# Kernel tuning notes

Hardware: AMD Instinct MI355X
Metric: run time of the kernel (lower is better)

The kernel has to match this reference:

```python
"""One inference step of a hybrid diffusion / flow-matching backbone (DEPTH layers, shared weights).

Each layer (pre-RMSNorm, adaLN shift/scale/gate from SiLU(cond) through a per-layer linear map):
  h = RMSNorm(x) * (1 + scale1) + shift1
  one combined input projection h @ w_in, columns split into
    HGRN2 head group (8 heads, key dim 128, value dim 128): q, i, f_fwd, f_bwd, g
    short-conv channel group (1024 channels): B, C, u
  HGRN2 (bidirectional): f = lb + (1-lb)*sigmoid(z_dir), k = 1 - f,
    S_t = diag(f_t) S_{t-1} + k_t i_t^T, o_t = S_t^T silu(q_t), chunkwise form,
    forward + backward directions summed, per-head RMSNorm, output gate silu(g)
  short conv: B * conv3(C * u), centred depthwise width-3 convolution
  concat(head groups) @ w_out, x += gate1 * mix
  x += gate2 * relu(RMSNorm(x)*(1+scale2)+shift2 @ w_mlp1)^2 @ w_mlp2
Final RMSNorm on both streams.

Context tokens (group i) are modulated by c_ctx and read only context tokens; latent
tokens (group ii) start each HGRN2 direction from the cached final context state of that
direction; the short conv treats context and latent as separate sequences. On the
latent grid (GRID_W columns, ROWS = n_tokens // GRID_W) the conv runs along rows in even
layers and along columns in odd layers.

Inputs:
  x_prompt  (BATCH, SEQ, D_MODEL)          context tokens of new requests
  x_sample  (DEC_BATCH, DEC_SEQ, D_MODEL)  noisy latent tokens
  state_hgrn (DEC_BATCH, DEPTH, 2, HG_HEADS, HG_DK, HG_DV) cached final context states
             for PAST_LEN context tokens (direction 0 = forward, 1 = backward)
  c (DEC_BATCH, D_MODEL), c_ctx (D_MODEL,), then weights.
Returns the tuple:
  y_prompt       (BATCH, SEQ, D_MODEL)
  y_sample       (DEC_BATCH, DEC_SEQ, D_MODEL)
  new_state_hgrn (BATCH, DEPTH, 2, HG_HEADS, HG_DK, HG_DV)
"""
import jax
import jax.numpy as jnp
from jax import lax

D_MODEL = 2048
BATCH = 16
SEQ = 256
DEPTH = 2
DEC_BATCH = 2
DEC_SEQ = 4096

GRID_W = 64
HG_HEADS = 8
HG_DK = 128
HG_DV = 128
HG_WIDTH = HG_HEADS * HG_DK
CV_WIDTH = D_MODEL - HG_HEADS * HG_DV
CONV_W = 3
CHUNK = 32
D_FF = 4 * D_MODEL
N_MOD = 6
IN_COLS = 5 * HG_WIDTH + 3 * CV_WIDTH
EPS = 1e-6


def rmsnorm(x, g):
    xf = x.astype(jnp.float32)
    y = xf * lax.rsqrt(jnp.mean(xf * xf, axis=-1, keepdims=True) + EPS)
    return (y * g.astype(jnp.float32)).astype(x.dtype)


def layer_lower_bounds(lower_bounds):
    p = jax.nn.softmax(lower_bounds.astype(jnp.float32), axis=0)
    return jnp.cumsum(p, axis=0) - p[0:1]


def hgrn2_log_forget(z, lb):
    return jax.nn.log_sigmoid(z) + jnp.log1p(lb * jnp.exp(-z))


def hgrn2_chunk_scan(q, k, v, logf, s0):
    bsz, seqlen = q.shape[0], q.shape[1]
    n_chunks = seqlen // CHUNK

    def to_chunks(a):
        return a.reshape(bsz, n_chunks, CHUNK, a.shape[2], a.shape[3]).transpose(1, 0, 3, 2, 4)

    qc, kc, vc, fc = to_chunks(q), to_chunks(k), to_chunks(v), to_chunks(logf)
    lower = jnp.tril(jnp.ones((CHUNK, CHUNK), dtype=bool))[:, :, None]

    def step(state, inp):
        qn, kn, vn, fn = inp
        b = jnp.cumsum(fn, axis=2)
        diff = b[:, :, :, None, :] - b[:, :, None, :, :]
        decay = jnp.where(lower, jnp.exp(jnp.where(lower, diff, 0.0)), 0.0)
        scores = jnp.einsum('bhtsd,bhsd->bhts', decay * qn[:, :, :, None, :], kn)
        out = (jnp.einsum('bhts,bhsv->bhtv', scores, vn)
               + jnp.einsum('bhtd,bhdv->bhtv', qn * jnp.exp(b), state))
        b_last = b[:, :, -1:, :]
        state = (jnp.exp(b_last[:, :, 0, :])[..., None] * state
                 + jnp.einsum('bhsd,bhsv->bhdv', kn * jnp.exp(b_last - b), vn))
        return state, out

    s_final, out = lax.scan(step, s0, (qc, kc, vc, fc))
    out = out.transpose(1, 0, 3, 2, 4).reshape(bsz, seqlen, HG_HEADS, HG_DV)
    return out, s_final


def hgrn2_bidirectional(q, v, z_f, z_b, lb, s0_f, s0_b):
    lb_f = lb[0].reshape(HG_HEADS, HG_DK)
    lb_b = lb[1].reshape(HG_HEADS, HG_DK)
    logf_f = hgrn2_log_forget(z_f, lb_f)
    o_f, s_f = hgrn2_chunk_scan(q, -jnp.expm1(logf_f), v, logf_f, s0_f)
    flip = lambda a: jnp.flip(a, axis=1)
    logf_b = flip(hgrn2_log_forget(z_b, lb_b))
    o_b, s_b = hgrn2_chunk_scan(flip(q), -jnp.expm1(logf_b), flip(v), logf_b, s0_b)
    return o_f + flip(o_b), s_f, s_b


def centred_conv3(u, w, axis):
    n = u.shape[axis]
    pad_cfg = [(0, 0)] * u.ndim
    pad_cfg[axis] = (1, 1)
    p = jnp.pad(u, pad_cfg)
    sl = lambda s: lax.slice_in_dim(p, s, s + n, axis=axis)
    return w[0] * sl(0) + w[1] * sl(1) + w[2] * sl(2)


def trunk_layer(x, mod, s0_f, s0_b, grid, norm1_g, norm2_g, w_in, lb, hg_norm_g,
                conv_w, w_out, w_mlp1, w_mlp2):
    bsz, seqlen, _ = x.shape
    shift1, scale1, gate1, shift2, scale2, gate2 = jnp.split(mod, N_MOD, axis=-1)
    h = rmsnorm(x, norm1_g) * (1 + scale1) + shift1
    proj = h @ w_in
    cuts = [HG_WIDTH, 2 * HG_WIDTH, 3 * HG_WIDTH, 4 * HG_WIDTH, 5 * HG_WIDTH,
            5 * HG_WIDTH + CV_WIDTH, 5 * HG_WIDTH + 2 * CV_WIDTH]
    q, iv, z_f, z_b, g_out, cv_b, cv_c, cv_u = jnp.split(proj, cuts, axis=-1)

    heads = lambda a: a.reshape(bsz, seqlen, HG_HEADS, -1).astype(jnp.float32)
    o, s_f, s_b = hgrn2_bidirectional(jax.nn.silu(heads(q)), heads(iv), heads(z_f), heads(z_b),
                                      lb, s0_f, s0_b)
    o = rmsnorm(o, hg_norm_g.reshape(HG_HEADS, HG_DV)).reshape(bsz, seqlen, HG_HEADS * HG_DV)
    o = o.astype(x.dtype) * jax.nn.silu(g_out)

    u = cv_c * cv_u
    if grid is None:
        conv = centred_conv3(u, conv_w, 1)
    else:
        rows, axis = grid
        conv = centred_conv3(u.reshape(bsz, rows, GRID_W, CV_WIDTH), conv_w, axis)
        conv = conv.reshape(bsz, seqlen, CV_WIDTH)
    y_conv = cv_b * conv

    mix = jnp.concatenate([o, y_conv], axis=-1) @ w_out
    x = x + gate1 * mix
    h2 = rmsnorm(x, norm2_g) * (1 + scale2) + shift2
    x = x + gate2 * (jnp.square(jax.nn.relu(h2 @ w_mlp1)) @ w_mlp2)
    return x, s_f, s_b


def setup_inputs(seed: int = 0) -> dict:
    key = jax.random.key(seed)
    ks = jax.random.split(key, 18)
    nrm = lambda k, shape, s: jax.random.normal(k, shape, jnp.float32) * s
    d_sc = D_MODEL ** -0.5
    return {
        'x_prompt': nrm(ks[0], (BATCH, SEQ, D_MODEL), 1.0),
        'x_sample': nrm(ks[1], (DEC_BATCH, DEC_SEQ, D_MODEL), 1.0),
        'state_hgrn': nrm(ks[2], (DEC_BATCH, DEPTH, 2, HG_HEADS, HG_DK, HG_DV), 0.5),
        'c': nrm(ks[3], (DEC_BATCH, D_MODEL), 1.0),
        'c_ctx': nrm(ks[4], (D_MODEL,), 1.0),
        'norm1_g': 1.0 + nrm(ks[5], (DEPTH, D_MODEL), 0.05),
        'norm2_g': 1.0 + nrm(ks[6], (DEPTH, D_MODEL), 0.05),
        'w_ada': nrm(ks[7], (DEPTH, D_MODEL, N_MOD * D_MODEL), 0.5 * d_sc),
        'b_ada': nrm(ks[8], (DEPTH, N_MOD * D_MODEL), 0.02),
        'w_in': nrm(ks[9], (DEPTH, D_MODEL, IN_COLS), d_sc),
        'lower_bounds': nrm(ks[10], (DEPTH, 2, HG_WIDTH), 0.5),
        'hg_norm_g': 1.0 + nrm(ks[11], (DEPTH, HG_HEADS * HG_DV), 0.05),
        'conv_w': nrm(ks[12], (DEPTH, CONV_W, CV_WIDTH), CONV_W ** -0.5),
        'w_out': nrm(ks[13], (DEPTH, D_MODEL, D_MODEL), d_sc),
        'w_mlp1': nrm(ks[14], (DEPTH, D_MODEL, D_FF), d_sc),
        'w_mlp2': nrm(ks[15], (DEPTH, D_FF, D_MODEL), D_FF ** -0.5),
        'final_g': 1.0 + nrm(ks[16], (D_MODEL,), 0.05),
    }


def reference(x_prompt, x_sample, state_hgrn, c, c_ctx, norm1_g, norm2_g, w_ada, b_ada, w_in,
              lower_bounds, hg_norm_g, conv_w, w_out, w_mlp1, w_mlp2, final_g):
    lbs = layer_lower_bounds(lower_bounds)
    rows = x_sample.shape[1] // GRID_W
    zero_state = jnp.zeros((x_prompt.shape[0], HG_HEADS, HG_DK, HG_DV), jnp.float32)
    xp, xs = x_prompt, x_sample
    new_states = []
    for l in range(DEPTH):
        weights = (norm1_g[l], norm2_g[l], w_in[l], lbs[l], hg_norm_g[l], conv_w[l],
                   w_out[l], w_mlp1[l], w_mlp2[l])
        mod_ctx = (jax.nn.silu(c_ctx) @ w_ada[l] + b_ada[l])[None, None, :]
        mod_lat = (jax.nn.silu(c) @ w_ada[l] + b_ada[l])[:, None, :]
        xp, s_f, s_b = trunk_layer(xp, mod_ctx, zero_state, zero_state, None, *weights)
        new_states.append(jnp.stack([s_f, s_b], axis=1))
        cache_l = state_hgrn[:, l].astype(jnp.float32)
        conv_axis = 2 if l % 2 == 0 else 1
        xs, _, _ = trunk_layer(xs, mod_lat, cache_l[:, 0], cache_l[:, 1], (rows, conv_axis), *weights)
    new_state_hgrn = jnp.stack(new_states, axis=1).astype(x_prompt.dtype)
    y_prompt = rmsnorm(xp, final_g)
    y_sample = rmsnorm(xs, final_g)
    return (y_prompt, y_sample, new_state_hgrn)
```

## Files before the change

kernel.hip:

```cpp
#include <hip/hip_runtime.h>
#include <hip/hip_cooperative_groups.h>
#include <cstdio>
namespace cg = cooperative_groups;

#ifndef REP_GBIG
#define REP_GBIG 1
#endif
#ifndef REP_HG
#define REP_HG 1
#endif
#ifndef REP_MISC
#define REP_MISC 1
#endif
#ifndef REP_PRO
#define REP_PRO 1
#endif
#ifndef REP_CB
#define REP_CB 1
#endif
#ifndef REP_H1
#define REP_H1 1
#endif
#ifndef MK_SINGLE
#define MK_SINGLE 1
// ... 79 lines not shown
        const bool half = (r == 0) ? (i == 0) : (i == 1);
        const int tau = 3 * q + (half ? 1 : (r == 0 ? 0 : 2));
        const int wg_split = x * (nwg >> 3) + tau;
        const int Ls = i * G + c; int ws = Ls < nwg ? Ls : 0; { const int qq = nwg / NXCD, rr = nwg % NXCD, xcd = ws % NXCD, off = ws / NXCD; ws = (xcd < rr ? xcd * (qq + 1) : rr * (qq + 1) + (xcd - rr) * qq) + off; }
        const int wgid = split ? wg_split : ws;
        const bool ok = split ? (i < 2) : (Ls < nwg);
        u.kt0 = (split && half && r == 1) ? (nt >> 1) : 0; u.nkt = (split && half) ? (nt >> 1) : nt; u.mode = (split && half) ? (r == 0 ? 1 : 2) : 0; u.slot = x * (G >> 4) + q;
        const int nig = WGM * nN, gid = wgid / nig, fm = gid * WGM, gsz = (nM - fm) < WGM ? (nM - fm) : WGM;
        u.pm = fm + ((wgid % nig) % gsz); u.pn = (wgid % nig) / gsz; return ok;
    }
};

template <int ACT  > struct EpiBf16 {
    static constexpr bool PERM = true;
    bf16_t* O; int ldc;
    __device__ __forceinline__ void operator()(const f32x4 (&acc)[2][2][4][2], const Unit& u, int wr, int wc, int fr, int fq) const {
        const int row0 = u.pm * BM + wr * 64 + fr; const int col0 = u.pn * BM + wc * 32 + 8 * fq;
        if (ACT == 0 && u.pn >= 24) {
            const int colq = 6144 + (u.pn - 24) * HALF + wc * 32 + 8 * fq;
#pragma unroll
            for (int ai = 0; ai < 2; ++ai)
#pragma unroll
                for (int m = 0; m < 4; ++m) { const f32x4 v0 = acc[ai][0][m][0] * acc[ai][1][m][0], v1 = acc[ai][0][m][1] * acc[ai][1][m][1];
                    u32x4 w; w.x = cvt_pk_bf16(v0[0], v0[1]); w.y = cvt_pk_bf16(v0[2], v0[3]); w.z = cvt_pk_bf16(v1[0], v1[1]); w.w = cvt_pk_bf16(v1[2], v1[3]);
                    *(u32x4*)(O + (size_t)(row0 + ai * HALF + m * 16) * ldc + colq) = w; }
            return;
        }
#pragma unroll
        for (int ai = 0; ai < 2; ++ai)
#pragma unroll
            for (int m = 0; m < 4; ++m) { bf16_t* rowp = O + (size_t)(row0 + ai * HALF + m * 16) * ldc + col0;
#pragma unroll
                for (int bj = 0; bj < 2; ++bj) { f32x4 v0 = acc[ai][bj][m][0], v1 = acc[ai][bj][m][1];
                    if (ACT == 0) { if (u.pn < 4) {
#pragma unroll
                        for (int j = 0; j < 4; ++j) { v0[j] = v0[j] * __builtin_amdgcn_rcpf(1.0f + __builtin_amdgcn_exp2f(v0[j] * -1.44269504f)); v1[j] = v1[j] * __builtin_amdgcn_rcpf(1.0f + __builtin_amdgcn_exp2f(v1[j] * -1.44269504f)); } } }
                    if (ACT == 1) {
#pragma unroll
                        for (int j = 0; j < 4; ++j) { const float a = fmaxf(v0[j], 0.f), b = fmaxf(v1[j], 0.f); v0[j] = a * a; v1[j] = b * b; } }
                    u32x4 w; w.x = cvt_pk_bf16(v0[0], v0[1]); w.y = cvt_pk_bf16(v0[2], v0[3]); w.z = cvt_pk_bf16(v1[0], v1[1]); w.w = cvt_pk_bf16(v1[2], v1[3]);
                    *(u32x4*)(rowp + bj * HALF) = w; } }
    }
};
struct EpiRes {
    static constexpr bool PERM = true;
    const float* xp; const float* xs; const bf16_t* xin; bf16_t* xout; const float* mod; int gate_off; int layer0;
    __device__ __forceinline__ void operator()(const f32x4 (&acc)[2][2][4][2], const Unit& u, int wr, int wc, int fr, int fq) const {
        const int grp = u.pm < 16 ? 0 : (u.pm < 32 ? 1 : 2);
        const float* gate = mod + grp * MODW + gate_off;
        const float* base = u.pm < 16 ? xp + (size_t)u.pm * BM * DM : xs + (size_t)(u.pm - 16) * BM * DM;
        const bf16_t* baseb = xin + (size_t)u.pm * BM * DM;
        bf16_t* out = xout + (size_t)u.pm * BM * DM;
        const int row0 = wr * 64 + fr, col0 = u.pn * BM + wc * 32 + 8 * fq;
        f32x4 gv[2][2];
#pragma unroll
        for (int bj = 0; bj < 2; ++bj)
#pragma unroll
            for (int n = 0; n < 2; ++n) gv[bj][n] = *(const f32x4*)(gate + col0 + bj * HALF + 4 * n);
#pragma unroll
        for (int ai = 0; ai < 2; ++ai)
#pragma unroll
            for (int m = 0; m < 4; ++m) { const size_t off = (size_t)(row0 + ai * HALF + m * 16) * DM + col0;
#pragma unroll
                for (int bj = 0; bj < 2; ++bj) {
                    f32x4 b0, b1;
                    if (layer0) { b0 = *(const f32x4*)(base + off + bj * HALF); b1 = *(const f32x4*)(base + off + bj * HALF + 4); }
                    else { float t8[8]; unpack8(*(const u32x4*)(baseb + off + bj * HALF), t8); b0 = (f32x4){t8[0], t8[1], t8[2], t8[3]}; b1 = (f32x4){t8[4], t8[5], t8[6], t8[7]}; }
// ... 181 lines not shown
    const int its = bal ? (light ? NGEMV * 8 : (256 - NGEMV) * 8) : G * 8;
    const int ite = bal ? (light ? NGEMV * 8 * XL : NIT) : NIT;
    for (int it = it0; it < ite; it += its) transpose_dispatch(a, 0, it, scr, lane);
}
__device__ __forceinline__ void side_transposes(CArgs& a, LAS unsigned char* lds, int lo, int hi, int wave, int lane, int G) {
    const int first = G >> 1; if ((int)blockIdx.x < first) return;
    LAS float* scr = (LAS float*)(lds + wave * 16384);
    for (int it = lo + ((int)blockIdx.x - first) * 8 + wave; it < hi; it += (G - first) * 8) transpose_dispatch(a, it / TI_L, it % TI_L, scr, lane);
}
__device__ __forceinline__ void finmod_phase(CArgs& a, int tid, int G) {
    const float* modp = (const float*)(a.ws + WS_MODP); float* mod = (float*)(a.ws + WS_MOD); const float* b_ada = a.in[I_BADA];
    for (int i = blockIdx.x * 512 + tid; i < 2 * 3 * MODW; i += G * 512) {
        const int l = i / (3 * MODW), r = i % (3 * MODW), g = r / MODW, c = r % MODW;
        float s = b_ada[l * MODW + c];
#pragma unroll
        for (int ks = 0; ks < KS_ADA; ++ks) s += modp[(size_t)((l * KS_ADA + ks) * 3 + g) * MODW + c];
        mod[i] = s;
    }
}

__device__ __forceinline__ const float* xrow_ptr(CArgs& a, int row) {
    return row < NCTX ? a.in[I_XP] + (size_t)row * DM : a.in[I_XS] + (size_t)(row - NCTX) * DM;
}
__device__ __forceinline__ void normmod_phase(CArgs& a, int layer0, const float* __restrict__ gvec, const float* __restrict__ mod, int sh_off, int sc_off, int wave, int lane, int G) {
    bf16_t* hb = (bf16_t*)(a.ws + WS_HB);
    const int gw = blockIdx.x * 8 + wave, NGW = G * 8;
    const int R = ((NTOK + NGW - 1) / NGW + 1) & ~1, rbeg = gw * R, rend = (rbeg + R < NTOK) ? rbeg + R : NTOK;
    int cur_grp = -1; f32x4 A[8], B[8];
    {
        for (int row = rbeg; row < rend; row += 2) {
            const int grp = row / NCTX;
            if (grp != cur_grp) { cur_grp = grp;
#pragma unroll
                for (int j = 0; j < 8; ++j) { const int col = (lane + 64 * (j >> 1)) * 8 + 4 * (j & 1); const f32x4 g4 = *(const f32x4*)(gvec + col), s4 = *(const f32x4*)(mod + grp * MODW + sc_off + col);
                    A[j] = g4 * (s4 + 1.0f); B[j] = *(const f32x4*)(mod + grp * MODW + sh_off + col); } }
            const bool has2 = row + 1 < rend; const int row2 = has2 ? row + 1 : row;
            f32x4 v[8], w2[8]; float ss = 0.f, ss2 = 0.f;
            if (layer0) { const float* s0 = xrow_ptr(a, row); const float* s1 = xrow_ptr(a, row2);
#pragma unroll
                for (int j = 0; j < 8; ++j) { const int col = (lane + 64 * (j >> 1)) * 8 + 4 * (j & 1); v[j] = *(const f32x4*)(s0 + col); w2[j] = *(const f32x4*)(s1 + col); } }
            else { const bf16_t* s0 = (const bf16_t*)(a.ws + WS_XRES) + (size_t)row * DM; const bf16_t* s1 = (const bf16_t*)(a.ws + WS_XRES) + (size_t)row2 * DM;
                u32x4 r0[4], r1[4];
#pragma unroll
                for (int jj = 0; jj < 4; ++jj) { r0[jj] = *(const u32x4*)(s0 + (lane + 64 * jj) * 8); r1[jj] = *(const u32x4*)(s1 + (lane + 64 * jj) * 8); }
#pragma unroll
                for (int jj = 0; jj < 4; ++jj) { float t0[8], t1[8]; unpack8(r0[jj], t0); unpack8(r1[jj], t1);
                    v[2 * jj] = (f32x4){t0[0], t0[1], t0[2], t0[3]}; v[2 * jj + 1] = (f32x4){t0[4], t0[5], t0[6], t0[7]};
                    w2[2 * jj] = (f32x4){t1[0], t1[1], t1[2], t1[3]}; w2[2 * jj + 1] = (f32x4){t1[4], t1[5], t1[6], t1[7]}; } }
#pragma unroll
            for (int j = 0; j < 8; ++j) { ss += (v[j].x * v[j].x + v[j].y * v[j].y) + (v[j].z * v[j].z + v[j].w * v[j].w); ss2 += (w2[j].x * w2[j].x + w2[j].y * w2[j].y) + (w2[j].z * w2[j].z + w2[j].w * w2[j].w); }
            const float rstd = rsqrtf(wave_sum(ss) * (1.0f / DM) + EPS), rstd2 = rsqrtf(wave_sum(ss2) * (1.0f / DM) + EPS);
#pragma unroll
            for (int jj = 0; jj < 4; ++jj) { const f32x4 y0 = v[2 * jj] * rstd * A[2 * jj] + B[2 * jj], y1 = v[2 * jj + 1] * rstd * A[2 * jj + 1] + B[2 * jj + 1];
                *(u32x4*)(hb + (size_t)row * DM + (lane + 64 * jj) * 8) = (u32x4){cvt_pk_bf16(y0.x, y0.y), cvt_pk_bf16(y0.z, y0.w), cvt_pk_bf16(y1.x, y1.y), cvt_pk_bf16(y1.z, y1.w)}; }
            if (has2) {
#pragma unroll
                for (int jj = 0; jj < 4; ++jj) { const f32x4 y0 = w2[2 * jj] * rstd2 * A[2 * jj] + B[2 * jj], y1 = w2[2 * jj + 1] * rstd2 * A[2 * jj + 1] + B[2 * jj + 1];
                    *(u32x4*)(hb + (size_t)row2 * DM + (lane + 64 * jj) * 8) = (u32x4){cvt_pk_bf16(y0.x, y0.y), cvt_pk_bf16(y0.z, y0.w), cvt_pk_bf16(y1.x, y1.y), cvt_pk_bf16(y1.z, y1.w)}; } }
        }
    }
}
__device__ __forceinline__ void final_phase(CArgs& a, int wave, int lane, int G) {
    const float* gvec = a.in[I_FING]; const bf16_t* xres = (const bf16_t*)(a.ws + WS_XRES);
    const int gw = blockIdx.x * 8 + wave, NGW = G * 8;
    f32x4 A[8];
#pragma unroll
    for (int j = 0; j < 8; ++j) A[j] = *(const f32x4*)(gvec + (lane + 64 * (j >> 1)) * 8 + 4 * (j & 1));
    for (int row = gw; row < NTOK; row += 3 * NGW) {
        int rr[3]; bool ok[3];
#pragma unroll
        for (int k = 0; k < 3; ++k) { ok[k] = row + k * NGW < NTOK; rr[k] = ok[k] ? row + k * NGW : row; }
        u32x4 r[3][4];
#pragma unroll
        for (int k = 0; k < 3; ++k)
#pragma unroll
            for (int jj = 0; jj < 4; ++jj) r[k][jj] = *(const u32x4*)(xres + (size_t)rr[k] * DM + (lane + 64 * jj) * 8);
#pragma unroll
        for (int k = 0; k < 3; ++k) {
            f32x4 v[8]; float ss = 0.f;
#pragma unroll
            for (int jj = 0; jj < 4; ++jj) { float t8[8]; unpack8(r[k][jj], t8); v[2 * jj] = (f32x4){t8[0], t8[1], t8[2], t8[3]}; v[2 * jj + 1] = (f32x4){t8[4], t8[5], t8[6], t8[7]}; }
#pragma unroll
            for (int j = 0; j < 8; ++j) ss += (v[j].x * v[j].x + v[j].y * v[j].y) + (v[j].z * v[j].z + v[j].w * v[j].w);
            const float rstd = rsqrtf(wave_sum(ss) * (1.0f / DM) + EPS);
            if (ok[k]) {
#pragma unroll
                for (int j = 0; j < 8; ++j) *(f32x4*)(a.out + (size_t)rr[k] * DM + (lane + 64 * (j >> 1)) * 8 + 4 * (j & 1)) = v[j] * rstd * A[j]; }
        }
    }
}

constexpr int H_LF = 0, H_SQ = 16384, H_KK = 32768, H_QT = 49152, H_KT = 57856, H_KPT = 66560, H_VT = 76800  , H_PM = 97280, H_DD = 99840, H_OT = 100352  , H_LB = 117248  ;
constexpr int QS = 136;
constexpr int TS = 40;
constexpr int OTS = 132;
constexpr int VRS = 132;

__device__ __forceinline__ void hgrn_phase(CArgs& a, LAS unsigned char* lds, int l, int pass, int tid, int wave, int lane, int G) {
    const bf16_t* __restrict__ proj = (const bf16_t*)(a.ws + WS_PROJ);
    float* segL = (float*)(a.ws + WS_SEGL); float* segD = (float*)(a.ws + WS_SEGD);
    LAS float* LF = (LAS float*)(lds + H_LF); LAS bf16_t* SQR = (LAS bf16_t*)(lds + H_SQ);
    LAS bf16_t* QT = (LAS bf16_t*)(lds + H_QT); LAS bf16_t* KT = (LAS bf16_t*)(lds + H_KT); LAS bf16_t* KPT = (LAS bf16_t*)(lds + H_KPT);
    LAS bf16_t* PM = (LAS bf16_t*)(lds + H_PM); LAS float* DD = (LAS float*)(lds + H_DD); LAS float* OT = (LAS float*)(lds + H_OT); LAS float* LBV = (LAS float*)(lds + H_LB);
    const int n16 = lane & 15, kg = lane >> 4;
    const int tok = tid >> 4, c8 = tid & 15;
    const int dk = tid & 127, tq = wave >> 1;
    for (int i = tid; i < 32 * TS; i += 512) PM[i] = 0;
    const int nlat = (pass == 1) ? 32 * (NSEG - 1) : 32 * NSEG;
    const int nitems = (pass == 1) ? nlat : nlat + 256;
    for (int item = blockIdx.x; item < nitems; item += G) {
        int b, h, dir, T0, L, c0, nch, seg = 0, chain = 0; bool lat;
        if (item < nlat) { lat = true; const int ns = (pass == 1) ? (NSEG - 1) : NSEG; chain = item / ns; seg = item % ns; b = chain >> 4; h = (chain >> 1) & 7; dir = chain & 1; T0 = NCTX + b * 4096; L = 4096; c0 = seg * SEGCH; nch = SEGCH; }
        else { lat = false; const int j = item - nlat; b = j >> 4; h = (j >> 1) & 7; dir = j & 1; T0 = b * 256; L = 256; c0 = 0; nch = 8; }
        const bool want_out = (pass == 3);
        bf16_t* __restrict__ ofd = (bf16_t*)(a.ws + WS_OF) + (size_t)dir * NTOK * HW;
        u32x4 rq, rz, rv;
        { const int p = 32 * c0 + tok; const int row = T0 + (dir ? (L - 1 - p) : p); const bf16_t* bp = proj + (size_t)row * INC + h * 128 + c8 * 8;
          rq = *(const u32x4*)(bp); rv = *(const u32x4*)(bp + 1024); rz = *(const u32x4*)(bp + 2048 + dir * 1024); }
        __syncthreads();
        if (tid < 128) { float v = 0.f; if (l != 0) { const float l0 = a.in[I_LB][(0 * 2 + dir) * HW + h * 128 + tid], l1 = a.in[I_LB][(1 * 2 + dir) * HW + h * 128 + tid]; v = __builtin_amdgcn_rcpf(1.0f + __expf(l0 - l1)); } LBV[tid] = v; }
        f32x4 S[8];
#pragma unroll
        for (int t = 0; t < 8; ++t) S[t] = (f32x4){0.f, 0.f, 0.f, 0.f};
        if (lat && pass == 3) {
            const float* s0 = a.in[I_STATE] + ((size_t)(((b * 2 + l) * 2 + dir) * 8 + h)) * 16384 + wave * 16 + n16;
#pragma unroll
            for (int t = 0; t < 8; ++t)
#pragma unroll
                for (int j = 0; j < 4; ++j) S[t][j] = s0[(16 * t + 4 * kg + j) * 128];
            asm volatile("" ::: "memory");
#pragma unroll 2
            for (int sj = 0; sj < seg; ++sj) {
                const float* Lp = segL + (size_t)(chain * NSEG + sj) * 16384 + tid * 4; const float* Dp = segD + (size_t)(chain * NSEG + sj) * 128;
#pragma unroll
                for (int t = 0; t < 8; ++t) { const f32x4 d4 = *(const f32x4*)(Dp + 16 * t + 4 * kg); S[t] = S[t] * d4 + *(const f32x4*)(Lp + t * 2048); }
            }
        }
        float dprod = 1.f;
        __syncthreads();
#pragma unroll 1
        for (int ci = 0; ci < nch; ++ci) {
            const int c = c0 + ci;
            LAS bf16_t* VR = (LAS bf16_t*)(lds + H_VT + (ci & 1) * 10240);
            {
                float zf[8]; unpack8(rz, zf);
                float lf[8], lb[8];
                if (l != 0) { const f32x4 b0 = *(const LAS f32x4*)(LBV + c8 * 8), b1 = *(const LAS f32x4*)(LBV + c8 * 8 + 4); lb[0] = b0.x; lb[1] = b0.y; lb[2] = b0.z; lb[3] = b0.w; lb[4] = b1.x; lb[5] = b1.y; lb[6] = b1.z; lb[7] = b1.w; }
                else {
#pragma unroll
                    for (int i = 0; i < 8; ++i) lb[i] = 0.f; }
#pragma unroll
                for (int i = 0; i < 8; ++i) {
                    const float sg = __builtin_amdgcn_rcpf(1.0f + __builtin_amdgcn_exp2f(zf[i] * -1.44269504f));
                    lf[i] = (l != 0) ? lb[i] + (1.0f - lb[i]) * sg : sg;
                }
                const int o = tok * 128 + c8 * 8;
                *(LAS f32x4*)(LF + o) = (f32x4){lf[0], lf[1], lf[2], lf[3]}; *(LAS f32x4*)(LF + o + 4) = (f32x4){lf[4], lf[5], lf[6], lf[7]};
                if (want_out) *(LAS u32x4*)(SQR + o) = rq;
                *(LAS u32x2*)(VR + tok * VRS + c8 * 8) = (u32x2){rv.x, rv.y}; *(LAS u32x2*)(VR + tok * VRS + c8 * 8 + 4) = (u32x2){rv.z, rv.w};
            }
            if (ci + 1 < nch) { const int p = 32 * (c + 1) + tok; const int row = T0 + (dir ? (L - 1 - p) : p); const bf16_t* bp = proj + (size_t)row * INC + h * 128 + c8 * 8;
                rq = *(const u32x4*)(bp); rv = *(const u32x4*)(bp + 1024); rz = *(const u32x4*)(bp + 2048 + dir * 1024); }
            LBAR();
            if (want_out && ci > 0) {
                const int p = 32 * (c - 1) + tok; const int row = T0 + (dir ? (L - 1 - p) : p); bf16_t* op = ofd + (size_t)row * HW + h * 128 + c8 * 8;
                { const f32x4 x0 = *(const LAS f32x4*)(OT + tok * OTS + c8 * 8), x1 = *(const LAS f32x4*)(OT + tok * OTS + c8 * 8 + 4);
                  *(u32x4*)(op) = (u32x4){cvt_pk_bf16(x0.x, x0.y), cvt_pk_bf16(x0.z, x0.w), cvt_pk_bf16(x1.x, x1.y), cvt_pk_bf16(x1.z, x1.w)}; }
            }
            {
                float g4[4];
#pragma unroll
                for (int k = 0; k < 4; ++k) { float s = 1.f;
#pragma unroll
                    for (int j = 0; j < 8; ++j) s *= LF[(8 * k + j) * 128 + dk];
                    g4[k] = s; }
                const float dlast = (g4[0] * g4[1]) * (g4[2] * g4[3]);
                const float pre = (tq > 0 ? g4[0] : 1.f) * (tq > 1 ? g4[1] : 1.f) * (tq > 2 ? g4[2] : 1.f);
                const float post = (tq < 3 ? g4[3] : 1.f) * (tq < 2 ? g4[2] : 1.f) * (tq < 1 ? g4[1] : 1.f);
                float own[8], pfx[8], sfx[8];
#pragma unroll
                for (int j = 0; j < 8; ++j) own[j] = LF[(8 * tq + j) * 128 + dk];
                { float run = pre;
#pragma unroll
                  for (int j = 0; j < 8; ++j) { run *= own[j]; pfx[j] = run; }
                  run = post;
#pragma unroll
                  for (int j = 7; j >= 0; --j) { sfx[j] = run; run *= own[j]; } }
// ... 61 lines not shown
        if (pass == 1) {
            float* Lp = segL + (size_t)(chain * NSEG + seg) * 16384 + tid * 4;
#pragma unroll
            for (int t = 0; t < 8; ++t) *(f32x4*)(Lp + t * 2048) = S[t];
            if (tq == 0) segD[(size_t)(chain * NSEG + seg) * 128 + dk] = dprod;
        } else if (!lat) {
            float* sp = a.out + (size_t)NTOK * DM + ((size_t)(((b * 2 + l) * 2 + dir) * 8 + h)) * 16384 + wave * 16 + n16;
#pragma unroll
            for (int t = 0; t < 8; ++t)
#pragma unroll
                for (int j = 0; j < 4; ++j) sp[(16 * t + 4 * kg + j) * 128] = S[t][j];
        }
    }
}

__device__ __forceinline__ void combine_phase(CArgs& a, int l, int wave, int lane, int G) {
    const bf16_t* __restrict__ proj = (const bf16_t*)(a.ws + WS_PROJ);
    const bf16_t* __restrict__ of = (const bf16_t*)(a.ws + WS_OF); const bf16_t* __restrict__ ob = of + (size_t)NTOK * HW;
    bf16_t* hb = (bf16_t*)(a.ws + WS_HB);
    const float* hgg = a.in[I_HGG] + l * HW + 16 * lane; const float* cw = a.in[I_CONVW] + l * 3 * HW + 16 * lane;
    const int gw = blockIdx.x * 8 + wave, NGW = G * 8;
    for (int t = gw; t < NTOK; t += NGW) {
        float o[16]; float ss = 0.f;
#pragma unroll
        for (int q = 0; q < 2; ++q) { float xf[8], xb[8]; unpack8(*(const u32x4*)(of + (size_t)t * HW + 16 * lane + 8 * q), xf); unpack8(*(const u32x4*)(ob + (size_t)t * HW + 16 * lane + 8 * q), xb);
#pragma unroll
            for (int i = 0; i < 8; ++i) { const float x = xf[i] + xb[i]; o[8 * q + i] = x; ss += x * x; } }
        ss += __shfl_xor(ss, 1); ss += __shfl_xor(ss, 2); ss += __shfl_xor(ss, 4);
        const float rstd = rsqrtf(ss * (1.0f / 128.0f) + EPS);
        const bf16_t* pr = proj + (size_t)t * INC + 16 * lane;
        float gf[16]; { float t8[8]; unpack8(*(const u32x4*)(pr + 4096), t8); for (int i = 0; i < 8; ++i) gf[i] = t8[i]; unpack8(*(const u32x4*)(pr + 4096 + 8), t8); for (int i = 0; i < 8; ++i) gf[8 + i] = t8[i]; }
        unsigned w[8];
#pragma unroll
        for (int i = 0; i < 8; ++i) { const float y0 = o[2 * i] * rstd * hgg[2 * i] * (gf[2 * i] * sigmoidf_fast(gf[2 * i])), y1 = o[2 * i + 1] * rstd * hgg[2 * i + 1] * (gf[2 * i + 1] * sigmoidf_fast(gf[2 * i + 1])); w[i] = cvt_pk_bf16(y0, y1); }
        *(u32x4*)(hb + (size_t)t * DM + 16 * lane) = (u32x4){w[0], w[1], w[2], w[3]}; *(u32x4*)(hb + (size_t)t * DM + 16 * lane + 8) = (u32x4){w[4], w[5], w[6], w[7]};
        int st; bool hp, hn;
        if (t < NCTX) { const int i = t & 255; st = 1; hp = i != 0; hn = i != 255; }
        else { const int i = (t - NCTX) & 4095; if ((l & 1) == 0) { const int cc = i & 63; st = 1; hp = cc != 0; hn = cc != 63; } else { st = 64; hp = i >= 64; hn = i < 4096 - 64; } }
        float uc[16], up[16], un[16], bb[16];
        { float x8[8];
#pragma unroll
          for (int hlf = 0; hlf < 2; ++hlf) {
            unpack8(*(const u32x4*)(pr + 6144 + 8 * hlf), x8);
#pragma unroll
            for (int i = 0; i < 8; ++i) uc[8 * hlf + i] = x8[i];
            if (hp) { unpack8(*(const u32x4*)(pr - (size_t)st * INC + 6144 + 8 * hlf), x8);
#pragma unroll
                for (int i = 0; i < 8; ++i) up[8 * hlf + i] = x8[i]; }
            else {
#pragma unroll
                for (int i = 0; i < 8; ++i) up[8 * hlf + i] = 0.f; }
            if (hn) { unpack8(*(const u32x4*)(pr + (size_t)st * INC + 6144 + 8 * hlf), x8);
#pragma unroll
                for (int i = 0; i < 8; ++i) un[8 * hlf + i] = x8[i]; }
            else {
#pragma unroll
                for (int i = 0; i < 8; ++i) un[8 * hlf + i] = 0.f; }
            unpack8(*(const u32x4*)(pr + 5120 + 8 * hlf), x8);
#pragma unroll
            for (int i = 0; i < 8; ++i) bb[8 * hlf + i] = x8[i];
          } }
#pragma unroll
        for (int i = 0; i < 8; ++i) {
            const float y0 = bb[2 * i] * (cw[2 * i] * up[2 * i] + cw[HW + 2 * i] * uc[2 * i] + cw[2 * HW + 2 * i] * un[2 * i]);
            const float y1 = bb[2 * i + 1] * (cw[2 * i + 1] * up[2 * i + 1] + cw[HW + 2 * i + 1] * uc[2 * i + 1] + cw[2 * HW + 2 * i + 1] * un[2 * i + 1]);
            w[i] = cvt_pk_bf16(y0, y1); }
        *(u32x4*)(hb + (size_t)t * DM + HW + 16 * lane) = (u32x4){w[0], w[1], w[2], w[3]}; *(u32x4*)(hb + (size_t)t * DM + HW + 16 * lane + 8) = (u32x4){w[4], w[5], w[6], w[7]};
// ... 66 lines not shown
__global__ void __launch_bounds__(512, 2) fwd_kernel(Args a) {
    extern __shared__ __attribute__((aligned(16))) unsigned char lds_raw[];
    LAS unsigned char* lds = (LAS unsigned char*)lds_raw;
    const int G = gridDim.x;
    cg::grid_group grid = cg::this_grid();
#define HB ((bf16_t*)(a.ws + WS_HB))
#define PROJ ((bf16_t*)(a.ws + WS_PROJ))
#define XRES ((bf16_t*)(a.ws + WS_XRES))
#define PH(p) (a.ph_lo <= (p) && (p) < a.ph_hi)
#define TIDS() CArgs* lap_ = (CArgs*)__builtin_amdgcn_kernarg_segment_ptr(); asm volatile("" : "+s"(lap_)); CArgs& a = *lap_; int tid = threadIdx.x; asm volatile("" : "+v"(tid)); const int lane = tid & 63, wave = __builtin_amdgcn_readfirstlane(tid >> 6); (void)lane; (void)wave
    volatile LAS unsigned* bst = (volatile LAS unsigned*)(lds + LDS_BYTES - 64);
    if (threadIdx.x == 0) { bst[0] = 0u; bst[1] = 0u; }
    unsigned* barw = (unsigned*)(a.ws + WS_BAR);
    const bool single = (a.ph_hi - a.ph_lo) > 1;
    __syncthreads();
    XcdBarrier xbar; xbar.bar = barw; xbar.x = 0; xbar.st = bst;
    if (single) xbar = xcd_barrier_post(barw, bst);
    if (a.ph_hi < 0) grid.sync();
#define SEAM(p) do { if ((p) + 1 < a.ph_hi) xcd_barrier(xbar); } while (0)
    if (PH(0)) { TIDS(); for (int rep = 0; rep < REP_PRO; ++rep) prologue_phase(a, lds, tid, wave, lane, G); SEAM(0); }
    if (PH(1)) { TIDS(); finmod_phase(a, tid, G); SEAM(1); }
#pragma unroll
    for (int l = 0; l < 2; ++l) {
        const int p0 = 2 + 9 * l;
#define mod ((const float*)(a.ws + WS_MOD) + (size_t)l * 3 * MODW)
        if (PH(p0 + 0)) { TIDS(); for (int rep = 0; rep < REP_MISC; ++rep) normmod_phase(a, l == 0, a.in[I_N1G] + l * DM, mod, 0 * DM, 1 * DM, wave, lane, G); SEAM(p0 + 0); }
        if (PH(p0 + 1)) { TIDS(); pg8::Gemm g{HB, (const bf16_t*)(a.ws + WS_WIN) + (size_t)l * DM * INC, NTOK, INC, DM, nullptr, nullptr}; pg8::StaticOrder S; S.init(NTOK, INC, DM, G, (int)blockIdx.x);
                  pg8::EpiBf16<0> E{PROJ, INC}; for (int rep = 0; rep < REP_GBIG; ++rep) pg8::gemm_phase<decltype(E), pg8::StaticOrder, false>(lds, g, S, E, tid); SEAM(p0 + 1); }
        if (PH(p0 + 2)) { TIDS(); if (NSEG > 1) for (int rep = 0; rep < REP_H1; ++rep) hgrn_phase(a, lds, l, 1, tid, wave, lane, G); SEAM(p0 + 2); }
        if (PH(p0 + 3)) { TIDS(); for (int rep = 0; rep < REP_HG; ++rep) hgrn_phase(a, lds, l, 3, tid, wave, lane, G); SEAM(p0 + 3); }
        if (PH(p0 + 4)) { TIDS(); for (int rep = 0; rep < REP_CB; ++rep) combine_phase(a, l, wave, lane, G); SEAM(p0 + 4); }
        if (PH(p0 + 5)) { TIDS(); pg8::Gemm g{HB, (const bf16_t*)(a.ws + WS_WOUT) + (size_t)l * DM * DM, NTOK, DM, DM, (float*)(a.ws + WS_PART), (unsigned*)(a.ws + WS_BAR) + SPLIT_FLAG_BASE + (l * 2 + 0) * 2048}; pg8::StaticOrder S; S.init(NTOK, DM, DM, G, (int)blockIdx.x);
                  pg8::EpiRes E{a.in[I_XP], a.in[I_XS], XRES, XRES, mod, 2 * DM, l == 0}; pg8::gemm_phase<pg8::EpiRes, pg8::StaticOrder, false>(lds, g, S, E, tid);
                  side_transposes(a, lds, l * TI_L + TI_IN + TI_OUT + TI_M1, (l + 1) * TI_L, wave, lane, G); SEAM(p0 + 5); }
        if (PH(p0 + 6)) { TIDS(); for (int rep = 0; rep < REP_MISC; ++rep) normmod_phase(a, 0, a.in[I_N2G] + l * DM, mod, 3 * DM, 4 * DM, wave, lane, G); SEAM(p0 + 6); }
        if (PH(p0 + 7)) { TIDS(); pg8::Gemm g{HB, (const bf16_t*)(a.ws + WS_WM1) + (size_t)l * DM * DFF, NTOK, DFF, DM, nullptr, nullptr}; pg8::StaticOrder S; S.init(NTOK, DFF, DM, G, (int)blockIdx.x);
                  pg8::EpiBf16<1> E{PROJ, DFF}; for (int rep = 0; rep < REP_GBIG; ++rep) pg8::gemm_phase<decltype(E), pg8::StaticOrder, false>(lds, g, S, E, tid); SEAM(p0 + 7); }
        if (PH(p0 + 8)) { TIDS(); pg8::Gemm g{PROJ, (const bf16_t*)(a.ws + WS_WM2) + (size_t)l * DFF * DM, NTOK, DM, DFF, (float*)(a.ws + WS_PART), (unsigned*)(a.ws + WS_BAR) + SPLIT_FLAG_BASE + (l * 2 + 1) * 2048}; pg8::StaticOrder S; S.init(NTOK, DM, DFF, G, (int)blockIdx.x);
                  pg8::EpiRes E{a.in[I_XP], a.in[I_XS], XRES, XRES, mod, 5 * DM, 0}; pg8::gemm_phase<pg8::EpiRes, pg8::StaticOrder, false>(lds, g, S, E, tid);
                  if (l == 0) side_transposes(a, lds, TI_L, 2 * TI_L - TI_M2, wave, lane, G); SEAM(p0 + 8); }
    }
    if (PH(20)) { TIDS(); for (int rep = 0; rep < REP_MISC; ++rep) final_phase(a, wave, lane, G); }
}

extern "C" void kernel_launch(void* const* d_in, const int* in_sizes, int n_in, void* d_out, int out_size, void* d_ws, size_t ws_size, hipStream_t stream) {
    static int grid = 0;
    if (grid == 0) {
        if (n_in != 17 || ws_size < WS_END) { fprintf(stderr, "kernel_launch: expected 17 inputs and >= %zu bytes of workspace, got %d / %zu\n", (size_t)WS_END, n_in, ws_size); grid = -1; return; }
        int dev = 0, cus = 0, per_cu = 0;
        hipGetDevice(&dev); hipDeviceGetAttribute(&cus, hipDeviceAttributeMultiprocessorCount, dev);
        if (hipFuncSetAttribute((const void*)fwd_kernel, hipFuncAttributeMaxDynamicSharedMemorySize, LDS_BYTES) != hipSuccess) { fprintf(stderr, "kernel_launch: hipFuncSetAttribute failed\n"); grid = -1; return; }
        if (hipOccupancyMaxActiveBlocksPerMultiprocessor(&per_cu, (const void*)fwd_kernel, 512, LDS_BYTES) != hipSuccess || per_cu < 1) { fprintf(stderr, "kernel_launch: occupancy query gave %d\n", per_cu); per_cu = 1; }
        (void)hipGetLastError();
        grid = cus * per_cu;
        fprintf(stderr, "kernel_launch: grid %d (%d CUs x %d)\n", grid, cus, per_cu);
    }
    if (grid < 0) return;
    Args a{};
    for (int i = 0; i < 17; ++i) a.in[i] = (const float*)d_in[i];
    a.out = (float*)d_out; a.ws = (unsigned char*)d_ws;
#if MK_SINGLE
    a.ph_lo = 0; a.ph_hi = NPHASE;
    if (hipMemsetAsync((char*)d_ws + WS_BAR, 0, (size_t)CTL_WORDS * 4, stream) != hipSuccess) { fprintf(stderr, "kernel_launch: memset of the barrier words failed\n"); return; }
    void* args[] = {&a};
    hipError_t e = hipLaunchCooperativeKernel((const void*)fwd_kernel, dim3(grid), dim3(512), args, LDS_BYTES, stream);
    if (e != hipSuccess) fprintf(stderr, "cooperative launch failed: %s (grid %d)\n", hipGetErrorString(e), grid);
#else
    for (int ph = 0; ph < NPHASE; ++ph) {
        if (NSEG == 1 && (ph == 4 || ph == 13)) continue;
        a.ph_lo = ph; a.ph_hi = ph + 1;
        hipLaunchKernelGGL(fwd_kernel, dim3(grid), dim3(512), LDS_BYTES, stream, a);
    }
#endif
// ... 2 lines not shown
```

Baseline: 3.068 ms.

## Move output-gate SiLU into projection epilogue, simplify norms and reschedule transposes

Applies SiLU to the g-gate column tiles inside the input-projection GEMM epilogue, so the combine phase multiplies by the precomputed gate instead of evaluating a sigmoid per element. RMSNorm phases switch from 16-byte to 8-byte strided loads and stores and unpack bf16 with shifts instead of unpack8. The forget-gate computation always reads lower bounds and clamps its logits. Side transposes are redistributed between phases: all layer-1 transposes now run after layer 0's MLP GEMM rather than partly after the layer-1 out-projection. Narrower memory accesses may cut bandwidth efficiency in the norm phases.

```diff
diff --git a/kernel.hip b/kernel.hip
--- a/kernel.hip
+++ b/kernel.hip
@@ -135,7 +135,7 @@
             for (int m = 0; m < 4; ++m) { bf16_t* rowp = O + (size_t)(row0 + ai * HALF + m * 16) * ldc + col0;
 #pragma unroll
                 for (int bj = 0; bj < 2; ++bj) { f32x4 v0 = acc[ai][bj][m][0], v1 = acc[ai][bj][m][1];
-                    if (ACT == 0) { if (u.pn < 4) {
+                    if (ACT == 0) { if (u.pn < 4 || (u.pn >= 16 && u.pn < 20)) {
 #pragma unroll
                         for (int j = 0; j < 4; ++j) { v0[j] = v0[j] * __builtin_amdgcn_rcpf(1.0f + __builtin_amdgcn_exp2f(v0[j] * -1.44269504f)); v1[j] = v1[j] * __builtin_amdgcn_rcpf(1.0f + __builtin_amdgcn_exp2f(v1[j] * -1.44269504f)); } } }
                     if (ACT == 1) {
@@ -383,31 +383,30 @@
             const int grp = row / NCTX;
             if (grp != cur_grp) { cur_grp = grp;
 #pragma unroll
-                for (int j = 0; j < 8; ++j) { const int col = (lane + 64 * (j >> 1)) * 8 + 4 * (j & 1); const f32x4 g4 = *(const f32x4*)(gvec + col), s4 = *(const f32x4*)(mod + grp * MODW + sc_off + col);
+                for (int j = 0; j < 8; ++j) { const int col = (lane + 64 * j) * 4; const f32x4 g4 = *(const f32x4*)(gvec + col), s4 = *(const f32x4*)(mod + grp * MODW + sc_off + col);
                     A[j] = g4 * (s4 + 1.0f); B[j] = *(const f32x4*)(mod + grp * MODW + sh_off + col); } }
             const bool has2 = row + 1 < rend; const int row2 = has2 ? row + 1 : row;
             f32x4 v[8], w2[8]; float ss = 0.f, ss2 = 0.f;
             if (layer0) { const float* s0 = xrow_ptr(a, row); const float* s1 = xrow_ptr(a, row2);
 #pragma unroll
-                for (int j = 0; j < 8; ++j) { const int col = (lane + 64 * (j >> 1)) * 8 + 4 * (j & 1); v[j] = *(const f32x4*)(s0 + col); w2[j] = *(const f32x4*)(s1 + col); } }
+                for (int j = 0; j < 8; ++j) { v[j] = *(const f32x4*)(s0 + (lane + 64 * j) * 4); w2[j] = *(const f32x4*)(s1 + (lane + 64 * j) * 4); } }
             else { const bf16_t* s0 = (const bf16_t*)(a.ws + WS_XRES) + (size_t)row * DM; const bf16_t* s1 = (const bf16_t*)(a.ws + WS_XRES) + (size_t)row2 * DM;
-                u32x4 r0[4], r1[4];
-#pragma unroll
-                for (int jj = 0; jj < 4; ++jj) { r0[jj] = *(const u32x4*)(s0 + (lane + 64 * jj) * 8); r1[jj] = *(const u32x4*)(s1 + (lane + 64 * jj) * 8); }
-#pragma unroll
-                for (int jj = 0; jj < 4; ++jj) { float t0[8], t1[8]; unpack8(r0[jj], t0); unpack8(r1[jj], t1);
-                    v[2 * jj] = (f32x4){t0[0], t0[1], t0[2], t0[3]}; v[2 * jj + 1] = (f32x4){t0[4], t0[5], t0[6], t0[7]};
-                    w2[2 * jj] = (f32x4){t1[0], t1[1], t1[2], t1[3]}; w2[2 * jj + 1] = (f32x4){t1[4], t1[5], t1[6], t1[7]}; } }
+                u32x2 r0[8], r1[8];
+#pragma unroll
+                for (int j = 0; j < 8; ++j) { r0[j] = *(const u32x2*)(s0 + (lane + 64 * j) * 4); r1[j] = *(const u32x2*)(s1 + (lane + 64 * j) * 4); }
+#pragma unroll
+                for (int j = 0; j < 8; ++j) { v[j] = (f32x4){__uint_as_float(r0[j].x << 16), __uint_as_float(r0[j].x & 0xffff0000u), __uint_as_float(r0[j].y << 16), __uint_as_float(r0[j].y & 0xffff0000u)};
+                                              w2[j] = (f32x4){__uint_as_float(r1[j].x << 16), __uint_as_float(r1[j].x & 0xffff0000u), __uint_as_float(r1[j].y << 16), __uint_as_float(r1[j].y & 0xffff0000u)}; } }
 #pragma unroll
             for (int j = 0; j < 8; ++j) { ss += (v[j].x * v[j].x + v[j].y * v[j].y) + (v[j].z * v[j].z + v[j].w * v[j].w); ss2 += (w2[j].x * w2[j].x + w2[j].y * w2[j].y) + (w2[j].z * w2[j].z + w2[j].w * w2[j].w); }
             const float rstd = rsqrtf(wave_sum(ss) * (1.0f / DM) + EPS), rstd2 = rsqrtf(wave_sum(ss2) * (1.0f / DM) + EPS);
 #pragma unroll
-            for (int jj = 0; jj < 4; ++jj) { const f32x4 y0 = v[2 * jj] * rstd * A[2 * jj] + B[2 * jj], y1 = v[2 * jj + 1] * rstd * A[2 * jj + 1] + B[2 * jj + 1];
-                *(u32x4*)(hb + (size_t)row * DM + (lane + 64 * jj) * 8) = (u32x4){cvt_pk_bf16(y0.x, y0.y), cvt_pk_bf16(y0.z, y0.w), cvt_pk_bf16(y1.x, y1.y), cvt_pk_bf16(y1.z, y1.w)}; }
+            for (int j = 0; j < 8; ++j) { const f32x4 y = v[j] * rstd * A[j] + B[j]; u32x2 w; w.x = cvt_pk_bf16(y.x, y.y); w.y = cvt_pk_bf16(y.z, y.w);
+                *(u32x2*)(hb + (size_t)row * DM + (lane + 64 * j) * 4) = w; }
             if (has2) {
 #pragma unroll
-                for (int jj = 0; jj < 4; ++jj) { const f32x4 y0 = w2[2 * jj] * rstd2 * A[2 * jj] + B[2 * jj], y1 = w2[2 * jj + 1] * rstd2 * A[2 * jj + 1] + B[2 * jj + 1];
-                    *(u32x4*)(hb + (size_t)row2 * DM + (lane + 64 * jj) * 8) = (u32x4){cvt_pk_bf16(y0.x, y0.y), cvt_pk_bf16(y0.z, y0.w), cvt_pk_bf16(y1.x, y1.y), cvt_pk_bf16(y1.z, y1.w)}; } }
+                for (int j = 0; j < 8; ++j) { const f32x4 y = w2[j] * rstd2 * A[j] + B[j]; u32x2 w; w.x = cvt_pk_bf16(y.x, y.y); w.y = cvt_pk_bf16(y.z, y.w);
+                    *(u32x2*)(hb + (size_t)row2 * DM + (lane + 64 * j) * 4) = w; } }
         }
     }
 }
@@ -416,27 +415,26 @@
     const int gw = blockIdx.x * 8 + wave, NGW = G * 8;
     f32x4 A[8];
 #pragma unroll
-    for (int j = 0; j < 8; ++j) A[j] = *(const f32x4*)(gvec + (lane + 64 * (j >> 1)) * 8 + 4 * (j & 1));
+    for (int j = 0; j < 8; ++j) A[j] = *(const f32x4*)(gvec + (lane + 64 * j) * 4);
     for (int row = gw; row < NTOK; row += 3 * NGW) {
         int rr[3]; bool ok[3];
 #pragma unroll
         for (int k = 0; k < 3; ++k) { ok[k] = row + k * NGW < NTOK; rr[k] = ok[k] ? row + k * NGW : row; }
-        u32x4 r[3][4];
+        u32x2 r[3][8];
 #pragma unroll
         for (int k = 0; k < 3; ++k)
 #pragma unroll
-            for (int jj = 0; jj < 4; ++jj) r[k][jj] = *(const u32x4*)(xres + (size_t)rr[k] * DM + (lane + 64 * jj) * 8);
+            for (int j = 0; j < 8; ++j) r[k][j] = *(const u32x2*)(xres + (size_t)rr[k] * DM + (lane + 64 * j) * 4);
 #pragma unroll
         for (int k = 0; k < 3; ++k) {
             f32x4 v[8]; float ss = 0.f;
 #pragma unroll
-            for (int jj = 0; jj < 4; ++jj) { float t8[8]; unpack8(r[k][jj], t8); v[2 * jj] = (f32x4){t8[0], t8[1], t8[2], t8[3]}; v[2 * jj + 1] = (f32x4){t8[4], t8[5], t8[6], t8[7]}; }
-#pragma unroll
-            for (int j = 0; j < 8; ++j) ss += (v[j].x * v[j].x + v[j].y * v[j].y) + (v[j].z * v[j].z + v[j].w * v[j].w);
+            for (int j = 0; j < 8; ++j) { v[j] = (f32x4){__uint_as_float(r[k][j].x << 16), __uint_as_float(r[k][j].x & 0xffff0000u), __uint_as_float(r[k][j].y << 16), __uint_as_float(r[k][j].y & 0xffff0000u)};
+                ss += (v[j].x * v[j].x + v[j].y * v[j].y) + (v[j].z * v[j].z + v[j].w * v[j].w); }
             const float rstd = rsqrtf(wave_sum(ss) * (1.0f / DM) + EPS);
             if (ok[k]) {
 #pragma unroll
-                for (int j = 0; j < 8; ++j) *(f32x4*)(a.out + (size_t)rr[k] * DM + (lane + 64 * (j >> 1)) * 8 + 4 * (j & 1)) = v[j] * rstd * A[j]; }
+                for (int j = 0; j < 8; ++j) *(f32x4*)(a.out + (size_t)rr[k] * DM + (lane + 64 * j) * 4) = v[j] * rstd * A[j]; }
         }
     }
 }
@@ -496,14 +494,12 @@
             {
                 float zf[8]; unpack8(rz, zf);
                 float lf[8], lb[8];
-                if (l != 0) { const f32x4 b0 = *(const LAS f32x4*)(LBV + c8 * 8), b1 = *(const LAS f32x4*)(LBV + c8 * 8 + 4); lb[0] = b0.x; lb[1] = b0.y; lb[2] = b0.z; lb[3] = b0.w; lb[4] = b1.x; lb[5] = b1.y; lb[6] = b1.z; lb[7] = b1.w; }
-                else {
-#pragma unroll
-                    for (int i = 0; i < 8; ++i) lb[i] = 0.f; }
+                { const f32x4 b0 = *(const LAS f32x4*)(LBV + c8 * 8), b1 = *(const LAS f32x4*)(LBV + c8 * 8 + 4); lb[0] = b0.x; lb[1] = b0.y; lb[2] = b0.z; lb[3] = b0.w; lb[4] = b1.x; lb[5] = b1.y; lb[6] = b1.z; lb[7] = b1.w; }
 #pragma unroll
                 for (int i = 0; i < 8; ++i) {
-                    const float sg = __builtin_amdgcn_rcpf(1.0f + __builtin_amdgcn_exp2f(zf[i] * -1.44269504f));
-                    lf[i] = (l != 0) ? lb[i] + (1.0f - lb[i]) * sg : sg;
+                    const float z = fminf(fmaxf(zf[i], -60.f), 60.f);
+                    const float sg = __builtin_amdgcn_rcpf(1.0f + __builtin_amdgcn_exp2f(z * -1.44269504f));
+                    lf[i] = lb[i] + (1.0f - lb[i]) * sg;
                 }
                 const int o = tok * 128 + c8 * 8;
                 *(LAS f32x4*)(LF + o) = (f32x4){lf[0], lf[1], lf[2], lf[3]}; *(LAS f32x4*)(LF + o + 4) = (f32x4){lf[4], lf[5], lf[6], lf[7]};
@@ -631,7 +627,7 @@
         float gf[16]; { float t8[8]; unpack8(*(const u32x4*)(pr + 4096), t8); for (int i = 0; i < 8; ++i) gf[i] = t8[i]; unpack8(*(const u32x4*)(pr + 4096 + 8), t8); for (int i = 0; i < 8; ++i) gf[8 + i] = t8[i]; }
         unsigned w[8];
 #pragma unroll
-        for (int i = 0; i < 8; ++i) { const float y0 = o[2 * i] * rstd * hgg[2 * i] * (gf[2 * i] * sigmoidf_fast(gf[2 * i])), y1 = o[2 * i + 1] * rstd * hgg[2 * i + 1] * (gf[2 * i + 1] * sigmoidf_fast(gf[2 * i + 1])); w[i] = cvt_pk_bf16(y0, y1); }
+        for (int i = 0; i < 8; ++i) { const float y0 = o[2 * i] * rstd * hgg[2 * i] * gf[2 * i], y1 = o[2 * i + 1] * rstd * hgg[2 * i + 1] * gf[2 * i + 1]; w[i] = cvt_pk_bf16(y0, y1); }
         *(u32x4*)(hb + (size_t)t * DM + 16 * lane) = (u32x4){w[0], w[1], w[2], w[3]}; *(u32x4*)(hb + (size_t)t * DM + 16 * lane + 8) = (u32x4){w[4], w[5], w[6], w[7]};
         int st; bool hp, hn;
         if (t < NCTX) { const int i = t & 255; st = 1; hp = i != 0; hn = i != 255; }
@@ -764,13 +760,13 @@
         if (PH(p0 + 4)) { TIDS(); for (int rep = 0; rep < REP_CB; ++rep) combine_phase(a, l, wave, lane, G); SEAM(p0 + 4); }
         if (PH(p0 + 5)) { TIDS(); pg8::Gemm g{HB, (const bf16_t*)(a.ws + WS_WOUT) + (size_t)l * DM * DM, NTOK, DM, DM, (float*)(a.ws + WS_PART), (unsigned*)(a.ws + WS_BAR) + SPLIT_FLAG_BASE + (l * 2 + 0) * 2048}; pg8::StaticOrder S; S.init(NTOK, DM, DM, G, (int)blockIdx.x);
                   pg8::EpiRes E{a.in[I_XP], a.in[I_XS], XRES, XRES, mod, 2 * DM, l == 0}; pg8::gemm_phase<pg8::EpiRes, pg8::StaticOrder, false>(lds, g, S, E, tid);
-                  side_transposes(a, lds, l * TI_L + TI_IN + TI_OUT + TI_M1, (l + 1) * TI_L, wave, lane, G); SEAM(p0 + 5); }
+                  if (l == 0) side_transposes(a, lds, TI_IN + TI_OUT + TI_M1, TI_L, wave, lane, G); SEAM(p0 + 5); }
         if (PH(p0 + 6)) { TIDS(); for (int rep = 0; rep < REP_MISC; ++rep) normmod_phase(a, 0, a.in[I_N2G] + l * DM, mod, 3 * DM, 4 * DM, wave, lane, G); SEAM(p0 + 6); }
         if (PH(p0 + 7)) { TIDS(); pg8::Gemm g{HB, (const bf16_t*)(a.ws + WS_WM1) + (size_t)l * DM * DFF, NTOK, DFF, DM, nullptr, nullptr}; pg8::StaticOrder S; S.init(NTOK, DFF, DM, G, (int)blockIdx.x);
                   pg8::EpiBf16<1> E{PROJ, DFF}; for (int rep = 0; rep < REP_GBIG; ++rep) pg8::gemm_phase<decltype(E), pg8::StaticOrder, false>(lds, g, S, E, tid); SEAM(p0 + 7); }
         if (PH(p0 + 8)) { TIDS(); pg8::Gemm g{PROJ, (const bf16_t*)(a.ws + WS_WM2) + (size_t)l * DFF * DM, NTOK, DM, DFF, (float*)(a.ws + WS_PART), (unsigned*)(a.ws + WS_BAR) + SPLIT_FLAG_BASE + (l * 2 + 1) * 2048}; pg8::StaticOrder S; S.init(NTOK, DM, DFF, G, (int)blockIdx.x);
                   pg8::EpiRes E{a.in[I_XP], a.in[I_XS], XRES, XRES, mod, 5 * DM, 0}; pg8::gemm_phase<pg8::EpiRes, pg8::StaticOrder, false>(lds, g, S, E, tid);
-                  if (l == 0) side_transposes(a, lds, TI_L, 2 * TI_L - TI_M2, wave, lane, G); SEAM(p0 + 8); }
+                  if (l == 0) side_transposes(a, lds, TI_L, 2 * TI_L, wave, lane, G); SEAM(p0 + 8); }
     }
     if (PH(20)) { TIDS(); for (int rep = 0; rep < REP_MISC; ++rep) final_phase(a, wave, lane, G); }
 }
```

Measured after the change: 3.028 ms, median of 2. Within noise of the previous version (-1.3%).
